# Optimization experiments

Measured on AMD Instinct MI355X. Metric: run time of the kernel, lower is better.

## Reference

```python
"""Hybrid bidirectional encoder trunk: DEPTH layers of parallel head groups (Hymba-style).

Each layer:
  x <- x + gate1(c) * W_out[ concat( ConformerConv(h), ShortGatedConv(h), DiffAttention(h) ) ],
       h = adaLN(RMSNorm(x); c), with all three groups read from one combined input projection h @ W_in
  x <- x + gate2(c) * SwiGLU(adaLN(RMSNorm(x); c))

Inputs:  x (BATCH, SEQ, D_MODEL) float32, c (BATCH, D_MODEL) float32, positions (SEQ,) int32,
         plus per-layer parameters stacked on a leading DEPTH axis.
Output:  (BATCH, SEQ, D_MODEL).
"""
import jax, jax.numpy as jnp
from jax import lax
import numpy as np

D_MODEL = 1024
BATCH = 32
SEQ = 2048
DEPTH = 4

CONF_WIDTH = D_MODEL // 4
CONF_KERNEL = 31
SC_WIDTH = D_MODEL // 4
SC_KERNEL = 3
ATTN_WIDTH = D_MODEL // 2
ATTN_HEADS = 4
V_HEAD_DIM = ATTN_WIDTH // ATTN_HEADS
QK_HEAD_DIM = V_HEAD_DIM // 2
D_MIX = CONF_WIDTH + SC_WIDTH + ATTN_WIDTH
QK_WIDTH = ATTN_HEADS * 2 * QK_HEAD_DIM
IN_WIDTH = 2 * CONF_WIDTH + 3 * SC_WIDTH + 2 * QK_WIDTH + ATTN_WIDTH
D_FF = -(-8 * D_MODEL // (3 * 256)) * 256
ROPE_THETA = 10000.0
Q_BLOCK = 128
EPS = 1e-6


def rms_norm(x, g):
    xf = x.astype(jnp.float32)
    y = xf * lax.rsqrt(jnp.mean(xf * xf, axis=-1, keepdims=True) + EPS)
    return (y * g.astype(jnp.float32)).astype(x.dtype)


def modulate(h, shift, scale):
    return h * (1.0 + scale[:, None, :]) + shift[:, None, :]


def depthwise_conv(u, w, b=None):
    k = w.shape[0]
    out = lax.conv_general_dilated(
        u, w[:, None, :].astype(u.dtype), window_strides=(1,),
        padding=[(k // 2, k // 2)], dimension_numbers=("NWC", "WIO", "NWC"),
        feature_group_count=u.shape[-1])
    if b is not None:
        out = out + b.astype(out.dtype)
    return out


def rope_tables(positions):
    inv_freq = ROPE_THETA ** (-jnp.arange(0, QK_HEAD_DIM, 2, dtype=jnp.float32) / QK_HEAD_DIM)
    ang = positions.astype(jnp.float32)[:, None] * inv_freq[None, :]
    ang = jnp.concatenate([ang, ang], axis=-1)
    return jnp.cos(ang), jnp.sin(ang)


def apply_rope(t, cos, sin):
    half = QK_HEAD_DIM // 2
    rot = jnp.concatenate([-t[..., half:], t[..., :half]], axis=-1)
    return t * cos[None, :, None, None, :] + rot * sin[None, :, None, None, :]


def conformer_conv(za, conv_w, conv_b, norm_g):
    val, gate = jnp.split(za, 2, axis=-1)
    u = val * jax.nn.sigmoid(gate)
    u = depthwise_conv(u, conv_w, conv_b)
    return jax.nn.silu(rms_norm(u, norm_g))


def short_gated_conv(zb, conv_w, norm_g):
    bg, cg, hv = jnp.split(zb, 3, axis=-1)
    y = bg * depthwise_conv(cg * hv, conv_w)
    return rms_norm(y, norm_g)


def diff_attention(zq, zk, zv, cos, sin, q_g, k_g, lq1, lk1, lq2, lk2, out_g, lambda_init):
    bsz, seq = zq.shape[0], zq.shape[1]
    q = zq.reshape(bsz, seq, ATTN_HEADS, 2, QK_HEAD_DIM)
    k = zk.reshape(bsz, seq, ATTN_HEADS, 2, QK_HEAD_DIM)
    v = zv.reshape(bsz, seq, ATTN_HEADS, V_HEAD_DIM)
    q = apply_rope(rms_norm(q, q_g), cos, sin) * (QK_HEAD_DIM ** -0.5)
    k = apply_rope(rms_norm(k, k_g), cos, sin)
    lam = (jnp.exp(jnp.sum(lq1.astype(jnp.float32) * lk1.astype(jnp.float32)))
           - jnp.exp(jnp.sum(lq2.astype(jnp.float32) * lk2.astype(jnp.float32)))
           + lambda_init)
    n_blk = seq // Q_BLOCK
    q_blocks = jnp.moveaxis(q.reshape(bsz, n_blk, Q_BLOCK, ATTN_HEADS, 2, QK_HEAD_DIM), 1, 0)

    def block(qb):
        s = jnp.einsum("bqhcd,bkhcd->bhcqk", qb, k).astype(jnp.float32)
        p = jax.nn.softmax(s, axis=-1)
        w = p[:, :, 0] - lam * p[:, :, 1]
        return jnp.einsum("bhqk,bkhe->bqhe", w, v.astype(jnp.float32))

    o = lax.map(block, q_blocks)
    o = jnp.moveaxis(o, 0, 1).reshape(bsz, seq, ATTN_HEADS, V_HEAD_DIM).astype(zv.dtype)
    o = rms_norm(o, out_g) * (1.0 - lambda_init)
    return o.reshape(bsz, seq, ATTN_WIDTH)


def swiglu(h, w_gate_up, w_down):
    g, u = jnp.split(h @ w_gate_up, 2, axis=-1)
    return (jax.nn.silu(g) * u) @ w_down


def setup_inputs(seed: int = 0) -> dict:
    key = jax.random.key(seed)
    ks = jax.random.split(key, 24)
    f32 = jnp.float32
    nrm = lambda k, shape, s: jax.random.normal(k, shape, f32) * s
    gain = lambda k, shape: 1.0 + 0.02 * jax.random.normal(k, shape, f32)
    L, D = DEPTH, D_MODEL
    return {
        "x": nrm(ks[0], (BATCH, SEQ, D), 1.0),
        "c": nrm(ks[1], (BATCH, D), 1.0),
        "positions": jnp.arange(SEQ, dtype=jnp.int32),
        "norm1_g": gain(ks[2], (L, D)),
        "norm2_g": gain(ks[3], (L, D)),
        "w_ada": nrm(ks[4], (L, D, 6 * D), D ** -0.5),
        "b_ada": nrm(ks[5], (L, 6 * D), 0.02),
        "w_in": nrm(ks[6], (L, D, IN_WIDTH), D ** -0.5),
        "conv_a_w": nrm(ks[7], (L, CONF_KERNEL, CONF_WIDTH), CONF_KERNEL ** -0.5),
        "conv_a_b": nrm(ks[8], (L, CONF_WIDTH), 0.02),
        "conv_a_norm_g": gain(ks[9], (L, CONF_WIDTH)),
        "conv_b_w": nrm(ks[10], (L, SC_KERNEL, SC_WIDTH), SC_KERNEL ** -0.5),
        "sc_norm_g": gain(ks[11], (L, SC_WIDTH)),
        "q_norm_g": gain(ks[12], (L, QK_HEAD_DIM)),
        "k_norm_g": gain(ks[13], (L, QK_HEAD_DIM)),
        "lam_q1": nrm(ks[14], (L, QK_HEAD_DIM), 0.1),
        "lam_k1": nrm(ks[15], (L, QK_HEAD_DIM), 0.1),
        "lam_q2": nrm(ks[16], (L, QK_HEAD_DIM), 0.1),
        "lam_k2": nrm(ks[17], (L, QK_HEAD_DIM), 0.1),
        "attn_norm_g": gain(ks[18], (L, V_HEAD_DIM)),
        "w_out": nrm(ks[19], (L, D_MIX, D), D_MIX ** -0.5),
        "w_gate_up": nrm(ks[20], (L, D, 2 * D_FF), D ** -0.5),
        "w_down": nrm(ks[21], (L, D_FF, D), D_FF ** -0.5),
    }


def reference(x, c, positions, norm1_g, norm2_g, w_ada, b_ada, w_in, conv_a_w, conv_a_b,
              conv_a_norm_g, conv_b_w, sc_norm_g, q_norm_g, k_norm_g, lam_q1, lam_k1,
              lam_q2, lam_k2, attn_norm_g, w_out, w_gate_up, w_down):
    cos, sin = rope_tables(positions)
    c_act = jax.nn.silu(c)
    split_idx = np.cumsum([2 * CONF_WIDTH, 3 * SC_WIDTH, QK_WIDTH, QK_WIDTH])
    for l in range(DEPTH):
        lambda_init = 0.8 - 0.6 * float(np.exp(-0.3 * l))
        mod = c_act @ w_ada[l] + b_ada[l]
        sh1, sc1, g1, sh2, sc2, g2 = jnp.split(mod, 6, axis=-1)

        h = modulate(rms_norm(x, norm1_g[l]), sh1, sc1)
        z = h @ w_in[l]
        za, zb, zq, zk, zv = jnp.split(z, split_idx, axis=-1)
        ya = conformer_conv(za, conv_a_w[l], conv_a_b[l], conv_a_norm_g[l])
        yb = short_gated_conv(zb, conv_b_w[l], sc_norm_g[l])
        yc = diff_attention(zq, zk, zv, cos, sin, q_norm_g[l], k_norm_g[l], lam_q1[l], lam_k1[l],
                            lam_q2[l], lam_k2[l], attn_norm_g[l], lambda_init)
        mix = jnp.concatenate([ya, yb, yc], axis=-1) @ w_out[l]
        x = x + g1[:, None, :] * mix

        h = modulate(rms_norm(x, norm2_g[l]), sh2, sc2)
        x = x + g2[:, None, :] * swiglu(h, w_gate_up[l], w_down[l])
    return x
```

## Files before the change

kernel.hip:

```cpp
#include <hip/hip_runtime.h>
#include <hip/hip_cooperative_groups.h>
#include <cstdio>
namespace cg = cooperative_groups;

#ifndef MK_MULTI
#define MK_MULTI 0
#endif

#define LAS __attribute__((address_space(3)))
#define DI __device__ __forceinline__
typedef unsigned short bf16_t;
typedef short bf16x8 __attribute__((ext_vector_type(8)));
typedef float f32x4 __attribute__((ext_vector_type(4)));
typedef float f32x2 __attribute__((ext_vector_type(2)));
typedef float f32x16 __attribute__((ext_vector_type(16)));
typedef unsigned u32x4 __attribute__((ext_vector_type(4)));
typedef unsigned u32x2 __attribute__((ext_vector_type(2)));
typedef __bf16 bf16x2n __attribute__((ext_vector_type(2)));

constexpr int NB = 32, SEQ = 2048, DM = 1024, MTOK = NB * SEQ, NL = 4, INW = 2816, DFF = 2816, GU = 2 * DFF;
constexpr int MODW = 6 * DM;
constexpr float EPS = 1e-6f;
constexpr float LOG2E = 1.4426950408889634f;
constexpr int LDS_BYTES = 131072;
constexpr int NPHASE = 1 + 8 * NL;

constexpr size_t WS_WT_IN = 0;
constexpr size_t WS_WT_OUT = WS_WT_IN + (size_t)NL * INW * DM * 2;
constexpr size_t WS_WT_GU = WS_WT_OUT + (size_t)NL * DM * DM * 2;
constexpr size_t WS_WT_DN = WS_WT_GU + (size_t)NL * GU * DM * 2;
constexpr size_t WS_MOD = WS_WT_DN + (size_t)NL * DM * DFF * 2;
constexpr size_t WS_ROPE = WS_MOD + (size_t)NL * NB * MODW * 4;
constexpr size_t WS_H = WS_ROPE + (size_t)2 * SEQ * 32 * 4;
constexpr size_t WS_Z = WS_H + (size_t)MTOK * DM * 2;
constexpr size_t WS_QH = WS_Z + (size_t)MTOK * INW * 2;
constexpr size_t WS_KH = WS_QH + (size_t)MTOK * 512 * 2;
constexpr size_t WS_MIX = WS_KH + (size_t)MTOK * 512 * 2;
constexpr size_t WS_END = WS_MIX + (size_t)MTOK * DM * 2;

struct Params {
    const float* x; const float* c; const int* pos;
    const float *norm1_g, *norm2_g, *w_ada, *b_ada, *w_in, *conv_a_w, *conv_a_b, *conv_a_norm_g, *conv_b_w, *sc_norm_g,
        *q_norm_g, *k_norm_g, *lam_q1, *lam_k1, *lam_q2, *lam_k2, *attn_norm_g, *w_out, *w_gate_up, *w_down;
    float* out; unsigned char* ws;
    int ph_lo, ph_hi;
};

DI unsigned pk2(float lo, float hi) { f32x2 v = {lo, hi}; return __builtin_bit_cast(unsigned, __builtin_convertvector(v, bf16x2n)); }
DI float bf_lo(unsigned u) { return __uint_as_float(u << 16); }
DI float bf_hi(unsigned u) { return __uint_as_float(u & 0xffff0000u); }
DI float wave_sum(float v) {
#pragma unroll
    for (int o = 1; o < 64; o <<= 1) v += __shfl_xor(v, o);
    return v;
}
DI float wave_max(float v) {
#pragma unroll
    for (int o = 1; o < 64; o <<= 1) v = fmaxf(v, __shfl_xor(v, o));
    return v;
}
DI int opq(int v) { asm volatile("" : "+v"(v)); return v; }
DI float sigmoidf_fast(float v) { return __builtin_amdgcn_rcpf(1.0f + __builtin_amdgcn_exp2f(-v * LOG2E)); }

namespace pg8 {
constexpr int BM = 256, BK = 64, HALF = 128, HTB = HALF * BK * 2, NXCD = 8, WGM = 8;
DI int lds_byte(int r, int c) { const int st = (r >> 4) * 2 + (c >> 5), rr = r & 15, cc = c & 31, ob = rr * 64 + cc * 2; return st * 1024 + (ob ^ (((ob >> 9) & 1) << 5)); }
DI void stage_rc(int b, int& R, int& C) { const int st = b / 1024, sb = b % 1024, swz = sb ^ (((sb >> 9) & 1) << 5); R = (st >> 1) * 16 + swz / 64; C = (st & 1) * 32 + (swz % 64) / 2; }
DI int perm32(int rho) { const int n = rho >> 4, i = rho & 15; return 8 * (i >> 2) + 4 * n + (i & 3); }
struct Unit { int pm, pn; };
struct Gemm { const bf16_t* A; const bf16_t* Bt; int M, N, K; };
struct StaticOrder {
    int nM, nN, nwg, G, c;
    DI void init(int M, int N, int G_, int c_) { nM = M / BM; nN = N / BM; nwg = nM * nN; G = G_; c = c_; }
    DI bool next(int i, Unit& u) const {
        const long L = (long)i * G + c; if (L >= nwg) return false;
        int wgid = (int)L; { const int q = nwg / NXCD, r = nwg % NXCD, xcd = wgid % NXCD, off = wgid / NXCD; wgid = (xcd < r ? xcd * (q + 1) : r * (q + 1) + (xcd - r) * q) + off; }
        const int nig = WGM * nN, gid = wgid / nig, fm = gid * WGM, gsz = (nM - fm) < WGM ? (nM - fm) : WGM;
        u.pm = fm + ((wgid % nig) % gsz); u.pn = (wgid % nig) / gsz; return true;
    }
};

struct EpiZ {
    static constexpr bool PERM = true;
    bf16_t* O; int ldc;
    DI void operator()(const f32x4 (&acc)[2][2][4][2], const Unit& u, int wr, int wc, int fr, int fq) const {
        const int row0 = u.pm * BM + wr * 64 + fr, col0 = u.pn * BM + wc * 32 + 8 * fq;
#pragma unroll
        for (int ai = 0; ai < 2; ++ai)
#pragma unroll
            for (int m = 0; m < 4; ++m) { bf16_t* rowp = O + (size_t)(row0 + ai * HALF + m * 16) * ldc + col0;
#pragma unroll
                for (int bj = 0; bj < 2; ++bj) { const f32x4 v0 = acc[ai][bj][m][0], v1 = acc[ai][bj][m][1];
                    u32x4 w; w.x = pk2(v0[0], v0[1]); w.y = pk2(v0[2], v0[3]); w.z = pk2(v1[0], v1[1]); w.w = pk2(v1[2], v1[3]);
                    *(u32x4*)(rowp + bj * HALF) = w; } }
    }
};
struct EpiRes {
    static constexpr bool PERM = false;
    const float* xin; float* xout; const float* gate;
    DI void operator()(const f32x4 (&acc)[2][2][4][2], const Unit& u, int wr, int wc, int fr, int fq) const {
        const int row0 = u.pm * BM + wr * 64 + fr, col0 = u.pn * BM + wc * 32 + 4 * fq, b = (u.pm * BM) / SEQ;
        f32x4 gv[2][2];
#pragma unroll
        for (int bj = 0; bj < 2; ++bj)
#pragma unroll
            for (int n = 0; n < 2; ++n) gv[bj][n] = *(const f32x4*)(gate + (size_t)b * MODW + col0 + bj * HALF + n * 16);
#pragma unroll
        for (int ai = 0; ai < 2; ++ai)
#pragma unroll
            for (int m = 0; m < 4; ++m) { const size_t off = (size_t)(row0 + ai * HALF + m * 16) * DM + col0;
#pragma unroll
                for (int bj = 0; bj < 2; ++bj)
#pragma unroll
                    for (int n = 0; n < 2; ++n) { const f32x4 xv = *(const f32x4*)(xin + off + bj * HALF + n * 16);
                        *(f32x4*)(xout + off + bj * HALF + n * 16) = xv + gv[bj][n] * acc[ai][bj][m][n]; }
                asm volatile("" ::: "memory"); }
    }
};
struct EpiSwiGLU {
    static constexpr bool PERM = true;
    bf16_t* O;
    DI void operator()(const f32x4 (&acc)[2][2][4][2], const Unit& u, int wr, int wc, int fr, int fq) const {
        const int row0 = u.pm * BM + wr * 64 + fr, colh = u.pn * 128 + wc * 16 + 4 * fq;
#pragma unroll
        for (int ai = 0; ai < 2; ++ai)
#pragma unroll
            for (int m = 0; m < 4; ++m) { bf16_t* rowp = O + (size_t)(row0 + ai * HALF + m * 16) * DFF + colh;
#pragma unroll
                for (int bj = 0; bj < 2; ++bj) { const f32x4 g = acc[ai][bj][m][0], uu = acc[ai][bj][m][1];
                    float a[4];
#pragma unroll
                    for (int i = 0; i < 4; ++i) a[i] = g[i] * sigmoidf_fast(g[i]) * uu[i];
                    u32x2 w; w.x = pk2(a[0], a[1]); w.y = pk2(a[2], a[3]);
                    *(u32x2*)(rowp + bj * 64) = w; } }
    }
};

template <class Epi, class Sched>
DI void gemm_phase(LAS unsigned char* lds, const Gemm g, const Sched& S, const Epi& E) {
    const int tid = opq(threadIdx.x), wid = __builtin_amdgcn_readfirstlane(tid >> 6), lane = tid & 63, wr = wid >> 2, wc = wid & 3, fr = lane & 15, fq = lane >> 4;
    const int K = g.K, nt = K / BK;
    unsigned voffA[2], voffB[2];
#pragma unroll
    for (int i = 0; i < 2; ++i) { int R, C; stage_rc(tid * 16 + i * 8192, R, C); const int Rb = Epi::PERM ? ((R & ~31) + perm32(R & 31)) : R;
        voffA[i] = (unsigned)(R * K + C) * 2u; voffB[i] = (unsigned)(Rb * K + C) * 2u; }
    const size_t kstep = (size_t)(BK * 2);
    const size_t hstep = (size_t)HALF * K * 2;
    const size_t tstep = 2 * hstep;
    const unsigned ldsw = (unsigned)wid * 1024u;
    const int aoff = lds_byte(wr * 64 + fr, fq * 8), boff = lds_byte(wc * 32 + fr, fq * 8);
#define PG8_SA(b, h) (((b) * 2 + (h)) * HTB)
#define PG8_SB(b, h) ((4 + (b) * 2 + (h)) * HTB)
#define PG8_STAGE(bufoff, gbase, voff) do { _Pragma("unroll") for (int _i = 0; _i < 2; ++_i) \
        __builtin_amdgcn_global_load_lds((const unsigned*)((const char*)(gbase) + (voff)[_i]), (LAS unsigned*)(lds + (bufoff) + ldsw + _i * 8192), 16, 0, 0); } while (0)
#define PG8_LDA(dst, b, h) do { _Pragma("unroll") for (int m = 0; m < 4; ++m) _Pragma("unroll") for (int k = 0; k < 2; ++k) dst[m][k] = *(const LAS bf16x8*)(lds + PG8_SA(b, h) + aoff + m * 2048 + k * 1024); } while (0)
#define PG8_LDB(dst, b, h) do { _Pragma("unroll") for (int n = 0; n < 2; ++n) _Pragma("unroll") for (int k = 0; k < 2; ++k) dst[n][k] = *(const LAS bf16x8*)(lds + PG8_SB(b, h) + boff + n * 2048 + k * 1024); } while (0)
#define PG8_MMA(ai, bj, At, Bt) do { __builtin_amdgcn_s_setprio(1); _Pragma("unroll") for (int m = 0; m < 4; ++m) _Pragma("unroll") for (int n = 0; n < 2; ++n) _Pragma("unroll") for (int k = 0; k < 2; ++k) \
        acc[ai][bj][m][n] = __builtin_amdgcn_mfma_f32_16x16x32_bf16(Bt[n][k], At[m][k], acc[ai][bj][m][n], 0, 0, 0); __builtin_amdgcn_s_setprio(0); } while (0)
#define PG8_WAIT_V(n) asm volatile("s_waitcnt vmcnt(" #n ")" ::: "memory")
#define PG8_WAIT_L(n) asm volatile("s_waitcnt lgkmcnt(" #n ")" ::: "memory")
#define PG8_BAR __builtin_amdgcn_s_barrier()
#define PG8_SCHED __builtin_amdgcn_sched_barrier(0)
    Unit cur, nxt; int ui = 0;
    if (!S.next(0, cur)) return;
    f32x4 acc[2][2][4][2];
#pragma unroll
    for (int a = 0; a < 2; ++a)
#pragma unroll
        for (int b = 0; b < 2; ++b)
#pragma unroll
            for (int m = 0; m < 4; ++m)
#pragma unroll
                for (int n = 0; n < 2; ++n) acc[a][b][m][n] = (f32x4){0.f, 0.f, 0.f, 0.f};
    bf16x8 At[4][2], B0[2][2], B1[2][2];
    const char* cA = (const char*)g.A + (size_t)cur.pm * tstep; const char* cB = (const char*)g.Bt + (size_t)cur.pn * tstep;
    PG8_STAGE(PG8_SB(0, 0), cB, voffB); PG8_STAGE(PG8_SA(0, 0), cA, voffA); PG8_STAGE(PG8_SB(0, 1), cB + hstep, voffB); PG8_STAGE(PG8_SA(0, 1), cA + hstep, voffA);
    if (wr == 1) PG8_BAR;
    PG8_WAIT_V(4); PG8_BAR;
    PG8_STAGE(PG8_SB(1, 0), cB + kstep, voffB); PG8_STAGE(PG8_SA(1, 0), cA + kstep, voffA); PG8_STAGE(PG8_SB(1, 1), cB + hstep + kstep, voffB);
    PG8_WAIT_V(6); PG8_BAR;
    for (;;) {
        const bool has_next = S.next(ui + 1, nxt);
        const char* nA = has_next ? (const char*)g.A + (size_t)nxt.pm * tstep : cA; const char* nB = has_next ? (const char*)g.Bt + (size_t)nxt.pn * tstep : cB;
        for (int t = 0; t < nt; t += 2) {
            const bool last = (t == nt - 2);
            const char* a1 = cA + (size_t)(t + 1) * kstep;
            const char* a2 = last ? nA : cA + (size_t)(t + 2) * kstep; const char* b2 = last ? nB : cB + (size_t)(t + 2) * kstep;
            const char* a3 = a2 + kstep; const char* b3 = b2 + kstep;
            PG8_LDB(B0, 0, 0); PG8_SCHED; PG8_LDA(At, 0, 0); PG8_STAGE(PG8_SA(1, 1), a1 + hstep, voffA);
            PG8_WAIT_L(8); PG8_BAR; PG8_WAIT_L(0); PG8_MMA(0, 0, At, B0); PG8_BAR; PG8_SCHED;
            PG8_LDB(B1, 0, 1); PG8_STAGE(PG8_SB(0, 0), b2, voffB);
            PG8_BAR; PG8_WAIT_L(0); PG8_MMA(0, 1, At, B1); PG8_BAR;
            PG8_LDA(At, 0, 1); PG8_STAGE(PG8_SA(0, 0), a2, voffA);
            PG8_BAR; PG8_WAIT_L(0); PG8_MMA(1, 0, At, B0); PG8_BAR; PG8_SCHED;
            PG8_STAGE(PG8_SB(0, 1), b2 + hstep, voffB);
            PG8_WAIT_V(6); PG8_BAR; PG8_MMA(1, 1, At, B1); PG8_BAR;
            PG8_LDB(B0, 1, 0); PG8_SCHED; PG8_LDA(At, 1, 0); PG8_STAGE(PG8_SA(0, 1), a2 + hstep, voffA);
            PG8_WAIT_L(8); PG8_BAR; PG8_WAIT_L(0); PG8_MMA(0, 0, At, B0); PG8_BAR; PG8_SCHED;
            PG8_LDB(B1, 1, 1); PG8_STAGE(PG8_SB(1, 0), b3, voffB);
            PG8_BAR; PG8_WAIT_L(0); PG8_MMA(0, 1, At, B1); PG8_BAR;
            PG8_LDA(At, 1, 1); PG8_STAGE(PG8_SA(1, 0), a3, voffA);
            PG8_BAR; PG8_WAIT_L(0); PG8_MMA(1, 0, At, B0); PG8_BAR; PG8_SCHED;
            PG8_STAGE(PG8_SB(1, 1), b3 + hstep, voffB);
            PG8_WAIT_V(6); PG8_BAR; PG8_MMA(1, 1, At, B1); PG8_BAR;
        }
        E(acc, cur, wr, wc, fr, fq);
        if (!has_next) break;
#pragma unroll
        for (int a = 0; a < 2; ++a)
#pragma unroll
            for (int b = 0; b < 2; ++b)
#pragma unroll
                for (int m = 0; m < 4; ++m)
#pragma unroll
                    for (int n = 0; n < 2; ++n) acc[a][b][m][n] = (f32x4){0.f, 0.f, 0.f, 0.f};
        cur = nxt; cA = nA; cB = nB; ++ui;
    }
    PG8_WAIT_V(0);
    if (wr == 0) PG8_BAR;
    PG8_BAR;
#undef PG8_SA
#undef PG8_SB
#undef PG8_STAGE
#undef PG8_LDA
#undef PG8_LDB
#undef PG8_MMA
#undef PG8_WAIT_V
#undef PG8_WAIT_L
#undef PG8_BAR
#undef PG8_SCHED
}
}

template <int MODE>
DI int wrow_map(int n) { if (MODE == 0) return n; const int isu = n >= DFF ? 1 : 0, j = n - isu * DFF; return 8 * (j >> 2) + 4 * isu + (j & 3); }
template <int MODE>
DI void p0_transpose_item(const float* W, int K, int N, bf16_t* WT, LAS float* scr, int item, int lane) {
    const int nblk = N / 32, kb = item / nblk, nb = item % nblk, k0 = 64 * kb, n0 = 32 * nb;
#pragma unroll 8
    for (int i = 0; i < 32; ++i) { const int kk = 2 * i + (lane >> 5); scr[kk * 33 + (lane & 31)] = W[(size_t)(k0 + kk) * N + n0 + (lane & 31)]; }
    asm volatile("s_waitcnt lgkmcnt(0)" ::: "memory");
    const int c = lane & 7;
#pragma unroll
    for (int j = 0; j < 4; ++j) { const int n = (lane >> 3) + 8 * j; const LAS float* s = scr + (8 * c) * 33 + n;
        u32x4 o; o.x = pk2(s[0 * 33], s[1 * 33]); o.y = pk2(s[2 * 33], s[3 * 33]); o.z = pk2(s[4 * 33], s[5 * 33]); o.w = pk2(s[6 * 33], s[7 * 33]);
        *(u32x4*)(WT + (size_t)wrow_map<MODE>(n0 + n) * K + k0 + 8 * c) = o; }
    asm volatile("s_waitcnt lgkmcnt(0)" ::: "memory");
}

DI void phase0(const Params& p, LAS unsigned char* lds) {
    const int tid = opq(threadIdx.x), lane = tid & 63, wave = tid >> 6, G = gridDim.x;
    {
        LAS float* cact = (LAS float*)lds;
        float* mod = (float*)(p.ws + WS_MOD);
        constexpr int NITEM = NL * (MODW / 64);
        for (int it = blockIdx.x; it < NITEM; it += G) {
            const int l = it / (MODW / 64), n0 = (it % (MODW / 64)) * 64;
            for (int idx = tid; idx < NB * DM; idx += 512) { const int k = idx >> 5, b = idx & 31; const float v = p.c[b * DM + k]; cact[idx] = v * sigmoidf_fast(v); }
            __syncthreads();
            float acc[32];
#pragma unroll
            for (int b = 0; b < 32; ++b) acc[b] = 0.f;
            const float* wp = p.w_ada + ((size_t)l * DM + 128 * wave) * MODW + n0 + lane;
            const LAS f32x4* cp = (const LAS f32x4*)(cact + (128 * wave) * 32);
#pragma unroll 8
            for (int kk = 0; kk < 128; ++kk) {
                const float wv = wp[(size_t)kk * MODW];
#pragma unroll
                for (int q = 0; q < 8; ++q) { const f32x4 cv = cp[kk * 8 + q]; acc[4 * q] += cv[0] * wv; acc[4 * q + 1] += cv[1] * wv; acc[4 * q + 2] += cv[2] * wv; acc[4 * q + 3] += cv[3] * wv; }
            }
            __syncthreads();
            LAS float* red = (LAS float*)lds;
#pragma unroll
            for (int b = 0; b < 32; ++b) red[(wave * 32 + b) * 64 + lane] = acc[b];
            __syncthreads();
#pragma unroll
            for (int j = 0; j < 4; ++j) { const int o = tid + 512 * j, b = o >> 6, n = o & 63; float s = p.b_ada[l * MODW + n0 + n];
#pragma unroll
                for (int w = 0; w < 8; ++w) s += red[(w * 32 + b) * 64 + n];
                mod[((size_t)l * NB + b) * MODW + n0 + n] = s; }
            __syncthreads();
        }
    }
    {
        LAS float* scr = (LAS float*)(lds + wave * 16384);
        const int gw = blockIdx.x * 8 + wave, NGW = G * 8;
        constexpr int I_IN = (DM / 64) * (INW / 32), I_OUT = (DM / 64) * (DM / 32), I_GU = (DM / 64) * (GU / 32), I_DN = (DFF / 64) * (DM / 32);
        constexpr int PER_L = I_IN + I_OUT + I_GU + I_DN;
        for (int it = gw; it < NL * PER_L; it += NGW) {
            const int l = it / PER_L; int r = it % PER_L;
            if (r < I_IN) { p0_transpose_item<0>(p.w_in + (size_t)l * DM * INW, DM, INW, (bf16_t*)(p.ws + WS_WT_IN) + (size_t)l * INW * DM, scr, r, lane); continue; } r -= I_IN;
            if (r < I_OUT) { p0_transpose_item<0>(p.w_out + (size_t)l * DM * DM, DM, DM, (bf16_t*)(p.ws + WS_WT_OUT) + (size_t)l * DM * DM, scr, r, lane); continue; } r -= I_OUT;
            if (r < I_GU) { p0_transpose_item<1>(p.w_gate_up + (size_t)l * DM * GU, DM, GU, (bf16_t*)(p.ws + WS_WT_GU) + (size_t)l * GU * DM, scr, r, lane); continue; } r -= I_GU;
            p0_transpose_item<0>(p.w_down + (size_t)l * DFF * DM, DFF, DM, (bf16_t*)(p.ws + WS_WT_DN) + (size_t)l * DM * DFF, scr, r, lane);
        }
    }
    {
        float* rc = (float*)(p.ws + WS_ROPE); float* rs = rc + SEQ * 32;
        for (int idx = blockIdx.x * 512 + tid; idx < SEQ * 32; idx += G * 512) {
            const int s = idx >> 5, i = idx & 31;
            const double inv = exp2(-(double)i * (13.287712379549449 / 32.0));
            const double rev = (double)p.pos[s] * inv * 0.15915494309189535;
            const float fr = (float)(rev - floor(rev));
            rc[idx] = __builtin_amdgcn_cosf(fr); rs[idx] = __builtin_amdgcn_sinf(fr);
        }
    }
}

DI void phase_norm(const float* x, const float* g, const float* modl, int sh_off, int sc_off, bf16_t* H) {
    const int tid = opq(threadIdx.x), lane = tid & 63, wave = tid >> 6, NGW = gridDim.x * 8;
    for (int rb = blockIdx.x * 8 + wave; rb < MTOK / 32; rb += NGW) {
        const int b = (rb * 32) / SEQ;
        f32x4 gs[4], sh[4];
#pragma unroll
        for (int j = 0; j < 4; ++j) { const int col = 4 * lane + 256 * j;
            const f32x4 gg = *(const f32x4*)(g + col), sc = *(const f32x4*)(modl + (size_t)b * MODW + sc_off + col);
            gs[j] = gg * (sc + 1.0f); sh[j] = *(const f32x4*)(modl + (size_t)b * MODW + sh_off + col); }
        for (int r = 0; r < 32; ++r) {
            const size_t row = (size_t)rb * 32 + r;
            const f32x4* xr = (const f32x4*)(x + row * DM) + lane;
            f32x4 v[4]; float s = 0.f;
#pragma unroll
            for (int j = 0; j < 4; ++j) { v[j] = xr[64 * j]; s += (v[j][0] * v[j][0] + v[j][1] * v[j][1]) + (v[j][2] * v[j][2] + v[j][3] * v[j][3]); }
            const float rstd = rsqrtf(wave_sum(s) * (1.f / DM) + EPS);
            u32x2* o8 = (u32x2*)(H + row * DM) + lane;
#pragma unroll
            for (int j = 0; j < 4; ++j) { const f32x4 y = v[j] * rstd * gs[j] + sh[j]; u32x2 w; w.x = pk2(y[0], y[1]); w.y = pk2(y[2], y[3]); o8[64 * j] = w; }
        }
    }
}

DI void phase_prep(const Params& p, int l, LAS unsigned char* lds) {
    const int tid = opq(threadIdx.x), lane = tid & 63, wave = tid >> 6, G = gridDim.x;
    const bf16_t* Z = (const bf16_t*)(p.ws + WS_Z);
    bf16_t* MIX = (bf16_t*)(p.ws + WS_MIX); bf16_t* QH = (bf16_t*)(p.ws + WS_QH); bf16_t* KH = (bf16_t*)(p.ws + WS_KH);
    const float* rc = (const float*)(p.ws + WS_ROPE); const float* rs = rc + SEQ * 32;
    LAS float* U = (LAS float*)lds;
    LAS float* CV = (LAS float*)(lds + 65536);
    const int cch = tid & 255, th = tid >> 8;
    float cw[31];
#pragma unroll
    for (int j = 0; j < 31; ++j) cw[j] = p.conv_a_w[((size_t)l * 31 + j) * 256 + cch];
    const float cbias = p.conv_a_b[l * 256 + cch];
    const f32x4 ga = *(const f32x4*)(p.conv_a_norm_g + l * 256 + 4 * lane);
    const f32x4 gb = *(const f32x4*)(p.sc_norm_g + l * 256 + 4 * lane);
    f32x4 wb[3];
#pragma unroll
    for (int j = 0; j < 3; ++j) wb[j] = *(const f32x4*)(p.conv_b_w + ((size_t)l * 3 + j) * 256 + 4 * lane);
    const int sub = lane & 7, d0 = sub * 8, dp = d0 ^ 32;
    float gq[8], gk[8], gqp[8], gkp[8];
#pragma unroll
    for (int i = 0; i < 8; ++i) { gq[i] = p.q_norm_g[l * 64 + d0 + i]; gk[i] = p.k_norm_g[l * 64 + d0 + i]; gqp[i] = p.q_norm_g[l * 64 + dp + i]; gkp[i] = p.k_norm_g[l * 64 + dp + i]; }
    const float qscale = LOG2E * 0.125f;
    const float sgn = (sub < 4) ? -1.f : 1.f;

    for (int it = blockIdx.x; it < MTOK / 32; it += G) {
        const int b = it >> 6, t0 = (it & 63) * 32;
        const size_t tokbase = (size_t)b * SEQ;
        for (int ci = tid; ci < 62 * 32; ci += 512) {
            const int row = ci >> 5, ch8 = ci & 31, tok = t0 - 15 + row;
            f32x4 o0 = {0.f, 0.f, 0.f, 0.f}, o1 = o0;
            if (tok >= 0 && tok < SEQ) {
                const bf16_t* zp = Z + (tokbase + tok) * INW + ch8 * 8;
                const u32x4 v = *(const u32x4*)zp, gt = *(const u32x4*)(zp + 256);
                o0[0] = bf_lo(v.x) * sigmoidf_fast(bf_lo(gt.x)); o0[1] = bf_hi(v.x) * sigmoidf_fast(bf_hi(gt.x));
                o0[2] = bf_lo(v.y) * sigmoidf_fast(bf_lo(gt.y)); o0[3] = bf_hi(v.y) * sigmoidf_fast(bf_hi(gt.y));
                o1[0] = bf_lo(v.z) * sigmoidf_fast(bf_lo(gt.z)); o1[1] = bf_hi(v.z) * sigmoidf_fast(bf_hi(gt.z));
                o1[2] = bf_lo(v.w) * sigmoidf_fast(bf_lo(gt.w)); o1[3] = bf_hi(v.w) * sigmoidf_fast(bf_hi(gt.w));
            }
            *(LAS f32x4*)(U + row * 256 + ch8 * 8) = o0; *(LAS f32x4*)(U + row * 256 + ch8 * 8 + 4) = o1;
        }
        __syncthreads();
#pragma unroll 1
        for (int chunk = 0; chunk < 2; ++chunk) {
            const int tb = th * 16 + chunk * 8;
            float uu[38];
#pragma unroll
            for (int i = 0; i < 38; ++i) uu[i] = U[(tb + i) * 256 + cch];
#pragma unroll
            for (int t = 0; t < 8; ++t) { float a = cbias;
#pragma unroll
                for (int j = 0; j < 31; ++j) a += cw[j] * uu[t + j];
                CV[(tb + t) * 256 + cch] = a; }
        }
        __syncthreads();
#pragma unroll
        for (int q = 0; q < 4; ++q) { const int t = wave * 4 + q;
            const f32x4 v = *(const LAS f32x4*)(CV + t * 256 + 4 * lane);
            const float ss = wave_sum((v[0] * v[0] + v[1] * v[1]) + (v[2] * v[2] + v[3] * v[3]));
            const f32x4 y = v * rsqrtf(ss * (1.f / 256.f) + EPS) * ga;
            f32x4 o;
#pragma unroll
            for (int i = 0; i < 4; ++i) o[i] = y[i] * sigmoidf_fast(y[i]);
            u32x2 w; w.x = pk2(o[0], o[1]); w.y = pk2(o[2], o[3]);
            *(u32x2*)(MIX + (tokbase + t0 + t) * DM + 4 * lane) = w; }
        {
            const int tw = t0 + wave * 4;
            f32x4 mrow[6], bgv[4];
#pragma unroll
            for (int r = 0; r < 6; ++r) { const int tok = tw - 1 + r; mrow[r] = (f32x4){0.f, 0.f, 0.f, 0.f};
                if (tok >= 0 && tok < SEQ) { const bf16_t* zp = Z + (tokbase + tok) * INW + 512 + 4 * lane;
                    const u32x2 cg = *(const u32x2*)(zp + 256), hv = *(const u32x2*)(zp + 512);
                    mrow[r][0] = bf_lo(cg.x) * bf_lo(hv.x); mrow[r][1] = bf_hi(cg.x) * bf_hi(hv.x); mrow[r][2] = bf_lo(cg.y) * bf_lo(hv.y); mrow[r][3] = bf_hi(cg.y) * bf_hi(hv.y);
                    if (r >= 1 && r <= 4) { const u32x2 bg = *(const u32x2*)zp; bgv[r - 1][0] = bf_lo(bg.x); bgv[r - 1][1] = bf_hi(bg.x); bgv[r - 1][2] = bf_lo(bg.y); bgv[r - 1][3] = bf_hi(bg.y); } } }
#pragma unroll
            for (int q = 0; q < 4; ++q) {
                const f32x4 y = bgv[q] * (wb[0] * mrow[q] + wb[1] * mrow[q + 1] + wb[2] * mrow[q + 2]);
                const float ss = wave_sum((y[0] * y[0] + y[1] * y[1]) + (y[2] * y[2] + y[3] * y[3]));
                const f32x4 o = y * rsqrtf(ss * (1.f / 256.f) + EPS) * gb;
                u32x2 w; w.x = pk2(o[0], o[1]); w.y = pk2(o[2], o[3]);
                *(u32x2*)(MIX + (tokbase + tw + q) * DM + 256 + 4 * lane) = w; }
        }
#pragma unroll 1
        for (int q = 0; q < 4; ++q) {
            const int ts = t0 + wave * 4 + q; const size_t tok = tokbase + ts;
            const f32x4 c0 = *(const f32x4*)(rc + ts * 32 + (sub & 3) * 8), c1 = *(const f32x4*)(rc + ts * 32 + (sub & 3) * 8 + 4);
            const f32x4 s0 = *(const f32x4*)(rs + ts * 32 + (sub & 3) * 8), s1 = *(const f32x4*)(rs + ts * 32 + (sub & 3) * 8 + 4);
            const float cs[8] = {c0[0], c0[1], c0[2], c0[3], c1[0], c1[1], c1[2], c1[3]};
            const float sn[8] = {s0[0], s0[1], s0[2], s0[3], s1[0], s1[1], s1[2], s1[3]};
#pragma unroll
            for (int qk = 0; qk < 2; ++qk) {
                const u32x4 raw = *(const u32x4*)(Z + tok * INW + 1280 + qk * 512 + lane * 8);
                float t[8] = {bf_lo(raw.x), bf_hi(raw.x), bf_lo(raw.y), bf_hi(raw.y), bf_lo(raw.z), bf_hi(raw.z), bf_lo(raw.w), bf_hi(raw.w)};
                float ss = 0.f;
#pragma unroll
                for (int i = 0; i < 8; ++i) ss += t[i] * t[i];
                ss += __shfl_xor(ss, 1); ss += __shfl_xor(ss, 2); ss += __shfl_xor(ss, 4);
                const float rstd = rsqrtf(ss * (1.f / 64.f) + EPS) * (qk == 0 ? qscale : 1.f);
                float o[8];
#pragma unroll
                for (int i = 0; i < 8; ++i) {
                    const float tp = __shfl_xor(t[i], 4);
                    const float a = t[i] * rstd * (qk == 0 ? gq[i] : gk[i]), bp = tp * rstd * (qk == 0 ? gqp[i] : gkp[i]);
                    o[i] = a * cs[i] + sgn * bp * sn[i];
                }
                u32x4 w; w.x = pk2(o[0], o[1]); w.y = pk2(o[2], o[3]); w.z = pk2(o[4], o[5]); w.w = pk2(o[6], o[7]);
                *(u32x4*)((qk == 0 ? QH : KH) + tok * 512 + lane * 8) = w;
            }
        }
        __syncthreads();
    }
}

constexpr int KROW = 272, VROW = 144, KBYTES = 64 * KROW, VBYTES = 128 * VROW, ABUF = KBYTES + VBYTES;
#define MFMA32(a, b, c) __builtin_amdgcn_mfma_f32_32x32x16_bf16((a), (b), (c), 0, 0, 0)

DI void phase_attn(const Params& p, int l, float lambda_init, LAS unsigned char* lds) {
    const int tid = opq(threadIdx.x), lane = tid & 63, wave = tid >> 6, G = gridDim.x, r = lane & 31, h = lane >> 5;
    const int rg = wave >> 1, hf = wave & 1;
    const bf16_t* Z = (const bf16_t*)(p.ws + WS_Z);
    const bf16_t* QH = (const bf16_t*)(p.ws + WS_QH); const bf16_t* KH = (const bf16_t*)(p.ws + WS_KH);
    bf16_t* MIX = (bf16_t*)(p.ws + WS_MIX);
    const float sa = wave_sum(p.lam_q1[l * 64 + lane] * p.lam_k1[l * 64 + lane]), sb = wave_sum(p.lam_q2[l * 64 + lane] * p.lam_k2[l * 64 + lane]);
    const float lam = expf(sa) - expf(sb) + lambda_init;
    const float oscale = 1.0f - lambda_init;
    const int kkey = tid >> 3, kch = tid & 7;
    const int vkp = tid & 31, vec = tid >> 5;
    const int vk = 2 * vkp, vkq = vk & 15;
    const int vpos = (vk & ~15) + 8 * ((vkq >> 2) & 1) + (vkq & 3) + 4 * (vkq >> 3);
    const int vcu = (G % 8 == 0) ? ((blockIdx.x & 7) * (G >> 3) + (blockIdx.x >> 3)) : blockIdx.x;
    LAS float* X = (LAS float*)lds + rg * (128 * 32);

    for (int it = vcu; it < NB * 4 * 16; it += G) {
        const int qblk = it & 15, head = (it >> 4) & 3, b = it >> 6;
        const size_t tokb = (size_t)b * SEQ;
        const size_t qtok = tokb + qblk * 128 + rg * 32 + r;
        bf16x8 qf[4];
#pragma unroll
        for (int kk = 0; kk < 4; ++kk) qf[kk] = *(const bf16x8*)(QH + qtok * 512 + head * 128 + hf * 64 + kk * 16 + h * 8);
        f32x16 o[4];
#pragma unroll
        for (int eb = 0; eb < 4; ++eb)
#pragma unroll
            for (int i = 0; i < 16; ++i) o[eb][i] = 0.f;
        float lsum = 0.f;
        const bf16_t* kg = KH + (tokb + kkey) * 512 + head * 128 + kch * 16;
        const bf16_t* vg = Z + (tokb + vk) * INW + 2304 + head * 128 + vec * 8;
        u32x4 kr0 = *(const u32x4*)kg, kr1 = *(const u32x4*)(kg + 8);
        u32x4 vr0 = *(const u32x4*)vg, vr1 = *(const u32x4*)(vg + INW);
#define ATT_WRITE(buf) do { LAS unsigned char* kb_ = lds + (buf) * ABUF; LAS unsigned char* vb_ = kb_ + KBYTES; \
            *(LAS u32x4*)(kb_ + kkey * KROW + kch * 32) = kr0; *(LAS u32x4*)(kb_ + kkey * KROW + kch * 32 + 16) = kr1; \
            _Pragma("unroll") for (int i_ = 0; i_ < 4; ++i_) { \
                *(LAS unsigned*)(vb_ + (vec * 8 + 2 * i_) * VROW + vpos * 2) = (vr0[i_] & 0xffffu) | (vr1[i_] << 16); \
                *(LAS unsigned*)(vb_ + (vec * 8 + 2 * i_ + 1) * VROW + vpos * 2) = (vr0[i_] >> 16) | (vr1[i_] & 0xffff0000u); } } while (0)
        ATT_WRITE(0);
        __syncthreads();
#pragma unroll 1
        for (int t = 0; t < SEQ / 64; ++t) {
            const bool more = (t + 1 < SEQ / 64);
            if (more) { const bf16_t* kg2 = kg + (size_t)(t + 1) * 64 * 512; const bf16_t* vg2 = vg + (size_t)(t + 1) * 64 * INW;
                kr0 = *(const u32x4*)kg2; kr1 = *(const u32x4*)(kg2 + 8); vr0 = *(const u32x4*)vg2; vr1 = *(const u32x4*)(vg2 + INW); }
            const LAS unsigned char* kb = lds + (t & 1) * ABUF; const LAS unsigned char* vb = kb + KBYTES;
#pragma unroll
            for (int kbk = 0; kbk < 2; ++kbk) {
                f32x16 s;
#pragma unroll
                for (int i = 0; i < 16; ++i) s[i] = 0.f;
#pragma unroll
                for (int kk = 0; kk < 4; ++kk) { const bf16x8 a = *(const LAS bf16x8*)(kb + (kbk * 32 + r) * KROW + hf * 128 + kk * 32 + h * 16); s = MFMA32(a, qf[kk], s); }
                float ls = 0.f;
#pragma unroll
                for (int i = 0; i < 16; ++i) { s[i] = __builtin_amdgcn_exp2f(s[i]); ls += s[i]; }
                lsum += ls;
                bf16x8 pf[2];
#pragma unroll
                for (int st = 0; st < 2; ++st) { u32x4 w; w.x = pk2(s[8 * st], s[8 * st + 1]); w.y = pk2(s[8 * st + 2], s[8 * st + 3]); w.z = pk2(s[8 * st + 4], s[8 * st + 5]); w.w = pk2(s[8 * st + 6], s[8 * st + 7]);
                    pf[st] = __builtin_bit_cast(bf16x8, w); }
#pragma unroll
                for (int st = 0; st < 2; ++st)
#pragma unroll
                    for (int eb = 0; eb < 4; ++eb) { const bf16x8 vf = *(const LAS bf16x8*)(vb + (eb * 32 + r) * VROW + (kbk * 2 + st) * 32 + h * 16);
                        o[eb] = MFMA32(vf, pf[st], o[eb]); }
            }
            if (more) ATT_WRITE((t + 1) & 1);
            __syncthreads();
        }
        const float lt = lsum + __shfl_xor(lsum, 32);
        if (hf == 1) {
            const float sc1 = lam / lt;
#pragma unroll
            for (int eb = 0; eb < 4; ++eb)
#pragma unroll
                for (int i = 0; i < 16; ++i) X[(eb * 32 + (i & 3) + 8 * (i >> 2) + 4 * h) * 32 + r] = o[eb][i] * sc1;
        }
        __syncthreads();
        if (hf == 0) {
            const float i0 = 1.0f / lt;
            float ss = 0.f;
#pragma unroll
            for (int eb = 0; eb < 4; ++eb)
#pragma unroll
                for (int i = 0; i < 16; ++i) { const float v = o[eb][i] * i0 - X[(eb * 32 + (i & 3) + 8 * (i >> 2) + 4 * h) * 32 + r]; o[eb][i] = v; ss += v * v; }
            ss += __shfl_xor(ss, 32);
            const float rn = rsqrtf(ss * (1.f / 128.f) + EPS) * oscale;
            bf16_t* orow = MIX + qtok * DM + 512 + head * 128;
#pragma unroll
            for (int eb = 0; eb < 4; ++eb)
#pragma unroll
                for (int g4 = 0; g4 < 4; ++g4) { const int e = eb * 32 + 8 * g4 + 4 * h;
                    const f32x4 gg = *(const f32x4*)(p.attn_norm_g + l * 128 + e);
                    u32x2 w; w.x = pk2(o[eb][4 * g4] * rn * gg[0], o[eb][4 * g4 + 1] * rn * gg[1]); w.y = pk2(o[eb][4 * g4 + 2] * rn * gg[2], o[eb][4 * g4 + 3] * rn * gg[3]);
                    *(u32x2*)(orow + e) = w; }
        }
        __syncthreads();
    }
#undef ATT_WRITE
}

__global__ void __launch_bounds__(512, 2) fwd_megakernel(Params p) {
    extern __shared__ __attribute__((aligned(16))) unsigned char shm[];
    LAS unsigned char* lds = (LAS unsigned char*)shm;
    cg::grid_group grid = cg::this_grid();
    const int G = gridDim.x, c = blockIdx.x;
    float* mod = (float*)(p.ws + WS_MOD);
    bf16_t* H = (bf16_t*)(p.ws + WS_H); bf16_t* Zb = (bf16_t*)(p.ws + WS_Z); bf16_t* MIX = (bf16_t*)(p.ws + WS_MIX);
    for (int ph = p.ph_lo; ph < p.ph_hi; ++ph) {
        if (ph > p.ph_lo) grid.sync();
        if (ph == 0) { phase0(p, lds); continue; }
        const int l = (ph - 1) >> 3, sub = (ph - 1) & 7;
        const float* modl = mod + (size_t)l * NB * MODW;
        const float* xcur = (l == 0) ? p.x : p.out;
        if (sub == 0) { phase_norm(xcur, p.norm1_g + l * DM, modl, 0, DM, H); }
        else if (sub == 1) { pg8::StaticOrder S; S.init(MTOK, INW, G, c); pg8::Gemm g{H, (const bf16_t*)(p.ws + WS_WT_IN) + (size_t)l * INW * DM, MTOK, INW, DM};
            pg8::EpiZ E{Zb, INW}; pg8::gemm_phase(lds, g, S, E); }
        else if (sub == 2) { phase_prep(p, l, lds); }
        else if (sub == 3) { const float lambda_init = 0.8f - 0.6f * expf(-0.3f * (float)l); phase_attn(p, l, lambda_init, lds); }
        else if (sub == 4 || sub == 7) {
            pg8::StaticOrder S; S.init(MTOK, DM, G, c);
            pg8::Gemm g; pg8::EpiRes E;
            if (sub == 4) { g = pg8::Gemm{MIX, (const bf16_t*)(p.ws + WS_WT_OUT) + (size_t)l * DM * DM, MTOK, DM, DM}; E = pg8::EpiRes{xcur, p.out, modl + 2 * DM}; }
            else { g = pg8::Gemm{Zb, (const bf16_t*)(p.ws + WS_WT_DN) + (size_t)l * DM * DFF, MTOK, DM, DFF}; E = pg8::EpiRes{p.out, p.out, modl + 5 * DM}; }
            pg8::gemm_phase(lds, g, S, E); }
        else if (sub == 5) { phase_norm(p.out, p.norm2_g + l * DM, modl, 3 * DM, 4 * DM, H); }
        else { pg8::StaticOrder S; S.init(MTOK, GU, G, c); pg8::Gemm g{H, (const bf16_t*)(p.ws + WS_WT_GU) + (size_t)l * GU * DM, MTOK, GU, DM};
            pg8::EpiSwiGLU E{Zb}; pg8::gemm_phase(lds, g, S, E); }
    }
}

extern "C" void kernel_launch(void* const* d_in, const int* in_sizes, int n_in, void* d_out, int out_size, void* d_ws, size_t ws_size, hipStream_t stream) {
    static int grid = 0;
    if (grid == 0) {
        if (n_in != 23 || ws_size < WS_END) { fprintf(stderr, "kernel_launch: unexpected n_in %d or ws_size %zu < %zu\n", n_in, ws_size, (size_t)WS_END); grid = -1; return; }
        int dev = 0, cus = 0, per_cu = 0;
        if (hipGetDevice(&dev) != hipSuccess || hipDeviceGetAttribute(&cus, hipDeviceAttributeMultiprocessorCount, dev) != hipSuccess) { grid = -1; return; }
        if (hipFuncSetAttribute((const void*)fwd_megakernel, hipFuncAttributeMaxDynamicSharedMemorySize, LDS_BYTES) != hipSuccess) { fprintf(stderr, "kernel_launch: hipFuncSetAttribute failed\n"); grid = -1; return; }
        if (hipOccupancyMaxActiveBlocksPerMultiprocessor(&per_cu, (const void*)fwd_megakernel, 512, LDS_BYTES) != hipSuccess || per_cu < 1) { fprintf(stderr, "kernel_launch: occupancy query says %d\n", per_cu); per_cu = 1; }
        (void)hipGetLastError();
        grid = cus;
    }
    if (grid < 0) return;
    Params p{};
    p.x = (const float*)d_in[0]; p.c = (const float*)d_in[1]; p.pos = (const int*)d_in[2];
    p.norm1_g = (const float*)d_in[3]; p.norm2_g = (const float*)d_in[4]; p.w_ada = (const float*)d_in[5]; p.b_ada = (const float*)d_in[6];
    p.w_in = (const float*)d_in[7]; p.conv_a_w = (const float*)d_in[8]; p.conv_a_b = (const float*)d_in[9]; p.conv_a_norm_g = (const float*)d_in[10];
    p.conv_b_w = (const float*)d_in[11]; p.sc_norm_g = (const float*)d_in[12]; p.q_norm_g = (const float*)d_in[13]; p.k_norm_g = (const float*)d_in[14];
    p.lam_q1 = (const float*)d_in[15]; p.lam_k1 = (const float*)d_in[16]; p.lam_q2 = (const float*)d_in[17]; p.lam_k2 = (const float*)d_in[18];
    p.attn_norm_g = (const float*)d_in[19]; p.w_out = (const float*)d_in[20]; p.w_gate_up = (const float*)d_in[21]; p.w_down = (const float*)d_in[22];
    p.out = (float*)d_out; p.ws = (unsigned char*)d_ws;
#if MK_MULTI
    for (int ph = 0; ph < NPHASE; ++ph) {
        p.ph_lo = ph; p.ph_hi = ph + 1;
        hipLaunchKernelGGL(fwd_megakernel, dim3(grid), dim3(512), LDS_BYTES, stream, p);
    }
#else
    p.ph_lo = 0; p.ph_hi = NPHASE;
    void* args[] = {&p};
    hipError_t e = hipLaunchCooperativeKernel((const void*)fwd_megakernel, dim3(grid), dim3(512), args, LDS_BYTES, stream);
    if (e != hipSuccess) fprintf(stderr, "kernel_launch: cooperative launch failed: %s (grid %d)\n", hipGetErrorString(e), grid);
#endif
}
```

Baseline: 11.29 ms.

## Replace cooperative grid.sync with hierarchical per-XCD atomic barrier

Replaces grid.sync between phases (after the first) with a custom two-level barrier: blocks first arrive on a per-XCD counter, then the last arriver of each XCD joins a top-level counter and releases its XCD via a generation word. This is meant to cut barrier cost across the roughly 32 phase transitions by reducing contention on a single global atomic. It also splits the residual epilogue's loads and stores into batches of two rows to expose more memory-level parallelism. The change adds a memset of the barrier region before each launch, a timeout fallback, 16 extra bytes of LDS, and a PROBE_SUB debug hook; the hand-written memory fences carry some correctness risk.

```diff
diff --git a/kernel.hip b/kernel.hip
--- a/kernel.hip
+++ b/kernel.hip
@@ -22,7 +22,7 @@
 constexpr int MODW = 6 * DM;
 constexpr float EPS = 1e-6f;
 constexpr float LOG2E = 1.4426950408889634f;
-constexpr int LDS_BYTES = 131072;
+constexpr int LDS_BYTES = 131072 + 16;
 constexpr int NPHASE = 1 + 8 * NL;
 
 constexpr size_t WS_WT_IN = 0;
@@ -36,7 +36,8 @@
 constexpr size_t WS_QH = WS_Z + (size_t)MTOK * INW * 2;
 constexpr size_t WS_KH = WS_QH + (size_t)MTOK * 512 * 2;
 constexpr size_t WS_MIX = WS_KH + (size_t)MTOK * 512 * 2;
-constexpr size_t WS_END = WS_MIX + (size_t)MTOK * DM * 2;
+constexpr size_t WS_BAR = WS_MIX + (size_t)MTOK * DM * 2;
+constexpr size_t WS_END = WS_BAR + 16384;
 
 struct Params {
     const float* x; const float* c; const int* pos;
@@ -108,13 +109,22 @@
 #pragma unroll
         for (int ai = 0; ai < 2; ++ai)
 #pragma unroll
-            for (int m = 0; m < 4; ++m) { const size_t off = (size_t)(row0 + ai * HALF + m * 16) * DM + col0;
-#pragma unroll
-                for (int bj = 0; bj < 2; ++bj)
-#pragma unroll
-                    for (int n = 0; n < 2; ++n) { const f32x4 xv = *(const f32x4*)(xin + off + bj * HALF + n * 16);
-                        *(f32x4*)(xout + off + bj * HALF + n * 16) = xv + gv[bj][n] * acc[ai][bj][m][n]; }
-                asm volatile("" ::: "memory"); }
+            for (int mp = 0; mp < 2; ++mp) {
+                f32x4 xv[2][2][2];
+#pragma unroll
+                for (int mm = 0; mm < 2; ++mm) { const size_t off = (size_t)(row0 + ai * HALF + (2 * mp + mm) * 16) * DM + col0;
+#pragma unroll
+                    for (int bj = 0; bj < 2; ++bj)
+#pragma unroll
+                        for (int n = 0; n < 2; ++n) xv[mm][bj][n] = *(const f32x4*)(xin + off + bj * HALF + n * 16); }
+#pragma unroll
+                for (int mm = 0; mm < 2; ++mm) { const size_t off = (size_t)(row0 + ai * HALF + (2 * mp + mm) * 16) * DM + col0;
+#pragma unroll
+                    for (int bj = 0; bj < 2; ++bj)
+#pragma unroll
+                        for (int n = 0; n < 2; ++n) *(f32x4*)(xout + off + bj * HALF + n * 16) = xv[mm][bj][n] + gv[bj][n] * acc[ai][bj][2 * mp + mm][n]; }
+                asm volatile("" ::: "memory");
+            }
     }
 };
 struct EpiSwiGLU {
@@ -547,6 +557,67 @@
 #undef ATT_WRITE
 }
 
+#define XB_TMO      128
+#define XB_XCNT(j)  (256  + 64 * (j))
+#define XB_XSUB(j)  (1280 + 64 * (j))
+#define XB_XGEN(j)  (2304 + 64 * (j))
+#define XB_TOP      3328
+#define XB_TOPGEN   3392
+#define XCD_BAR_WORDS 3456
+#define XB_SPIN_CAP (1u << 20)
+DI unsigned xb_ld(unsigned* p)              { return __hip_atomic_load(p, __ATOMIC_RELAXED, __HIP_MEMORY_SCOPE_AGENT); }
+DI unsigned xb_add(unsigned* p, unsigned v) { return __hip_atomic_fetch_add(p, v, __ATOMIC_RELAXED, __HIP_MEMORY_SCOPE_AGENT); }
+DI unsigned xb_xcc_id() { return (unsigned)__builtin_amdgcn_s_getreg((3 << 11) | 20) & 0xFu; }
+#define XB_SPIN(cond, bar) do { unsigned _sp = 0; while (cond) { __builtin_amdgcn_s_sleep(1); \
+    if ((++_sp & 255u) == 0u) { if (xb_ld(&(bar)[XB_TMO])) break; if (_sp > XB_SPIN_CAP) { atomicAdd(&(bar)[XB_TMO], 1u); break; } } } } while (0)
+struct XcdBarrier { unsigned* bar; unsigned x; volatile LAS unsigned* st; };
+DI XcdBarrier xcd_barrier_post(unsigned* bar, volatile LAS unsigned* st) {
+    XcdBarrier b; b.bar = bar; b.x = xb_xcc_id(); b.st = st;
+    if (threadIdx.x == 0) (void)xb_add(&bar[XB_XCNT(b.x)], 1u);
+    return b;
+}
+DI void xcd_barrier_complete(unsigned* bar, unsigned x, unsigned& nloc, unsigned& nx) {
+    const unsigned G = gridDim.x * gridDim.y * gridDim.z;
+    unsigned sum, cnt, mine, sp = 0u;
+    for (;;) {
+        sum = 0u; cnt = 0u; mine = 0u;
+#pragma unroll
+        for (unsigned j = 0; j < 16; ++j) { const unsigned c = xb_ld(&bar[XB_XCNT(j)]); sum += c; cnt += (c > 0u) ? 1u : 0u; mine = (j == x) ? c : mine; }
+        if (sum == G) break;
+        __builtin_amdgcn_s_sleep(1);
+        if ((++sp & 255u) == 0u) { if (xb_ld(&bar[XB_TMO])) break; if (sp > XB_SPIN_CAP) { atomicAdd(&bar[XB_TMO], 1u); break; } }
+    }
+    nloc = mine > 0u ? mine : 1u; nx = cnt > 0u ? cnt : 1u;
+}
+DI void xcd_barrier(const XcdBarrier& b) {
+    asm volatile("s_waitcnt vmcnt(0)" ::: "memory");
+    __syncthreads();
+    if (threadIdx.x == 0) {
+        unsigned* bar = b.bar;
+        __builtin_amdgcn_s_waitcnt(0);
+        unsigned nloc = b.st[0], nx = b.st[1];
+        if (nloc == 0u) { xcd_barrier_complete(bar, b.x, nloc, nx); b.st[0] = nloc; b.st[1] = nx; }
+        const unsigned old = xb_add(&bar[XB_XSUB(b.x)], 1u);
+        const unsigned gen = old / nloc;
+        if (old + 1u == (gen + 1u) * nloc) {
+            __builtin_amdgcn_fence(__ATOMIC_RELEASE, "agent");
+            asm volatile("s_waitcnt vmcnt(0)" ::: "memory");
+            const unsigned og = xb_add(&bar[XB_TOP], 1u);
+            const unsigned tg = og / nx;
+            if (og + 1u == (tg + 1u) * nx) xb_add(&bar[XB_TOPGEN], 1u);
+            else XB_SPIN(xb_ld(&bar[XB_TOPGEN]) == tg, bar);
+            __builtin_amdgcn_fence(__ATOMIC_ACQUIRE, "agent");
+            xb_add(&bar[XB_XGEN(b.x)], 1u);
+            asm volatile("s_waitcnt vmcnt(0)" ::: "memory");
+        } else {
+            XB_SPIN(xb_ld(&bar[XB_XGEN(b.x)]) == gen, bar);
+            __builtin_amdgcn_fence(__ATOMIC_ACQUIRE, "agent");
+            asm volatile("s_waitcnt vmcnt(0)" ::: "memory");
+        }
+    }
+    __syncthreads();
+}
+
 __global__ void __launch_bounds__(512, 2) fwd_megakernel(Params p) {
     extern __shared__ __attribute__((aligned(16))) unsigned char shm[];
     LAS unsigned char* lds = (LAS unsigned char*)shm;
@@ -554,10 +625,17 @@
     const int G = gridDim.x, c = blockIdx.x;
     float* mod = (float*)(p.ws + WS_MOD);
     bf16_t* H = (bf16_t*)(p.ws + WS_H); bf16_t* Zb = (bf16_t*)(p.ws + WS_Z); bf16_t* MIX = (bf16_t*)(p.ws + WS_MIX);
+    volatile LAS unsigned* bst = (volatile LAS unsigned*)(lds + 131072);
+    if (threadIdx.x < 4) bst[threadIdx.x] = 0u;
+    __syncthreads();
+    const XcdBarrier xb = xcd_barrier_post((unsigned*)(p.ws + WS_BAR), bst);
     for (int ph = p.ph_lo; ph < p.ph_hi; ++ph) {
-        if (ph > p.ph_lo) grid.sync();
+        if (ph > p.ph_lo) { if (ph == p.ph_lo + 1) grid.sync(); else xcd_barrier(xb); }
         if (ph == 0) { phase0(p, lds); continue; }
         const int l = (ph - 1) >> 3, sub = (ph - 1) & 7;
+#ifdef PROBE_SUB
+        for (int rep = 0; rep < ((sub == PROBE_SUB) ? 2 : 1); ++rep) { if (rep) xcd_barrier(xb);
+#endif
         const float* modl = mod + (size_t)l * NB * MODW;
         const float* xcur = (l == 0) ? p.x : p.out;
         if (sub == 0) { phase_norm(xcur, p.norm1_g + l * DM, modl, 0, DM, H); }
@@ -574,6 +652,9 @@
         else if (sub == 5) { phase_norm(p.out, p.norm2_g + l * DM, modl, 3 * DM, 4 * DM, H); }
         else { pg8::StaticOrder S; S.init(MTOK, GU, G, c); pg8::Gemm g{H, (const bf16_t*)(p.ws + WS_WT_GU) + (size_t)l * GU * DM, MTOK, GU, DM};
             pg8::EpiSwiGLU E{Zb}; pg8::gemm_phase(lds, g, S, E); }
+#ifdef PROBE_SUB
+        }
+#endif
     }
 }
 
@@ -589,6 +670,7 @@
         grid = cus;
     }
     if (grid < 0) return;
+    if (hipMemsetAsync((char*)d_ws + WS_BAR, 0, 16384, stream) != hipSuccess) { fprintf(stderr, "kernel_launch: memset of the barrier word failed\n"); return; }
     Params p{};
     p.x = (const float*)d_in[0]; p.c = (const float*)d_in[1]; p.pos = (const int*)d_in[2];
     p.norm1_g = (const float*)d_in[3]; p.norm2_g = (const float*)d_in[4]; p.w_ada = (const float*)d_in[5]; p.b_ada = (const float*)d_in[6];
```

Measured after the change: 10.66 ms. 1.06x faster.
